# Kernel tuning notes

Hardware: AMD Instinct MI355X
Metric: run time of the kernel (lower is better)

Reference implementation:

```python
"""Hybrid bidirectional encoder trunk (DEPTH layers), run on two request groups with shared weights.

Each layer: h = RMSNorm(x); one combined input projection of h is partitioned into three parallel
head groups: (A) a multi-scale centred pooling mixer (4 channel groups, windows 2/4/8/16),
(B) bidirectional grouped-query self-attention with per-head RMS-normalised q/k and 2-D axial rotary
positions on a GRID_W-wide token grid, swept in 128-query blocks, and (C) 4-head cross-attention into
256 memory tokens. Every group has its own SiLU gate path from the same projection. Gated group outputs
are concatenated, passed through one output projection, RMS-normalised (sandwich norm) and added to x.

Inputs:  x_prompt (BATCH, SEQ, D_MODEL), x_sample (DEC_BATCH, DEC_SEQ, D_MODEL),
         mem_prompt (BATCH, 256, D_MODEL), mem_sample (DEC_BATCH, 256, D_MODEL), per-layer stacked weights.
Outputs: (y_prompt (BATCH, SEQ, D_MODEL), y_sample (DEC_BATCH, DEC_SEQ, D_MODEL)).
"""
import jax, jax.numpy as jnp
from jax import lax
import numpy as np

D_MODEL = 1024
BATCH = 16
SEQ = 2048
DEPTH = 2
DEC_BATCH = 4
DEC_SEQ = 4096

GRID_W = 64
N_MEM = 256
HEAD_DIM = 64
N_HEADS = 8
N_KV_HEADS = 2
ATTN_W = N_HEADS * HEAD_DIM
KV_W = N_KV_HEADS * HEAD_DIM
POOL_W = 256
POOL_WINDOWS = (2, 4, 8, 16)
POOL_GROUP = POOL_W // len(POOL_WINDOWS)
N_XHEADS = 4
XATTN_W = N_XHEADS * HEAD_DIM
MIX_W = POOL_W + ATTN_W + XATTN_W
IN_W = 2 * POOL_W + 2 * ATTN_W + 2 * KV_W + 2 * XATTN_W
Q_BLOCK = 128
ROPE_THETA = 10000.0
ROPE_PAIRS = HEAD_DIM // 4
EPS = 1e-6


def rms_norm(x, g):
    xf = x.astype(jnp.float32)
    y = xf * lax.rsqrt(jnp.mean(xf * xf, axis=-1, keepdims=True) + EPS)
    return (y * g.astype(jnp.float32)).astype(x.dtype)


def axial_rope(T):
    rows = T // GRID_W
    row = jnp.repeat(jnp.arange(rows), GRID_W).astype(jnp.float32)
    col = jnp.tile(jnp.arange(GRID_W), rows).astype(jnp.float32)
    freqs = ROPE_THETA ** (-jnp.arange(ROPE_PAIRS, dtype=jnp.float32) / ROPE_PAIRS)
    ang = jnp.stack([row[:, None] * freqs, col[:, None] * freqs], axis=1)
    return jnp.cos(ang), jnp.sin(ang)


def apply_rope(x, cos, sin):
    B, T, H, D = x.shape
    xr = x.astype(jnp.float32).reshape(B, T, H, 2, 2, ROPE_PAIRS)
    a, b = xr[..., 0, :], xr[..., 1, :]
    c, s = cos[None, :, None], sin[None, :, None]
    out = jnp.stack([a * c - b * s, b * c + a * s], axis=-2)
    return out.reshape(B, T, H, D).astype(x.dtype)


def multiscale_pool(u, pool_w, pool_scale):
    B, T, _ = u.shape
    uf = u.astype(jnp.float32)
    cs = jnp.concatenate([jnp.zeros((B, 1, POOL_W), jnp.float32), jnp.cumsum(uf, axis=1)], axis=1)
    t = jnp.arange(T)
    outs = []
    for g, w in enumerate(POOL_WINDOWS):
        lo = jnp.clip(t - w // 2, 0, T)
        hi = jnp.clip(t + w - w // 2, 0, T)
        sl = slice(g * POOL_GROUP, (g + 1) * POOL_GROUP)
        csg = cs[:, :, sl]
        cnt = (hi - lo).astype(jnp.float32)[None, :, None]
        mean = (jnp.take(csg, hi, axis=1) - jnp.take(csg, lo, axis=1)) / cnt
        d = (mean - uf[:, :, sl]).astype(u.dtype)
        outs.append(jnp.einsum('btc,cd->btd', d, pool_w[g]))
    return jnp.concatenate(outs, axis=-1) * pool_scale


def block_self_attention(q, k, v):
    B, T, H, D = q.shape
    G = H // N_KV_HEADS
    nb = T // Q_BLOCK
    qb = q.reshape(B, nb, Q_BLOCK, N_KV_HEADS, G, D).transpose(1, 0, 2, 3, 4, 5)
    scale = D ** -0.5

    def one_block(qblk):
        s = jnp.einsum('bqkgd,bskd->bkgqs', qblk, k, preferred_element_type=jnp.float32) * scale
        p = jax.nn.softmax(s, axis=-1)
        return jnp.einsum('bkgqs,bskd->bqkgd', p.astype(v.dtype), v)

    o = lax.map(one_block, qb)
    return o.transpose(1, 0, 2, 3, 4, 5).reshape(B, T, H * D)


def memory_attention(q, k, v):
    B, T, XH, D = q.shape
    s = jnp.einsum('bthd,bmhd->bhtm', q, k, preferred_element_type=jnp.float32) * (D ** -0.5)
    p = jax.nn.softmax(s, axis=-1)
    return jnp.einsum('bhtm,bmhd->bthd', p.astype(v.dtype), v).reshape(B, T, XH * D)


SPLITS = [int(i) for i in np.cumsum([POOL_W, POOL_W, ATTN_W, KV_W, KV_W, ATTN_W, XATTN_W])]


def hybrid_layer(x, mem, cos, sin, norm_pre, norm_post, w_in, pool_w, pool_scale,
                 q_norm, k_norm, mem_norm, w_mem_kv, w_out):
    B, T, _ = x.shape
    h = rms_norm(x, norm_pre)
    z = jnp.einsum('btd,de->bte', h, w_in)
    u_pool, g_pool, q, k, v, g_attn, q_x, g_x = jnp.split(z, SPLITS, axis=-1)

    pool_out = multiscale_pool(u_pool, pool_w, pool_scale) * jax.nn.silu(g_pool)

    q = apply_rope(rms_norm(q.reshape(B, T, N_HEADS, HEAD_DIM), q_norm), cos, sin)
    k = apply_rope(rms_norm(k.reshape(B, T, N_KV_HEADS, HEAD_DIM), k_norm), cos, sin)
    v = v.reshape(B, T, N_KV_HEADS, HEAD_DIM)
    attn_out = block_self_attention(q, k, v) * jax.nn.silu(g_attn)

    mh = rms_norm(mem, mem_norm)
    kv_m = jnp.einsum('bmd,de->bme', mh, w_mem_kv)
    k_m, v_m = jnp.split(kv_m, [XATTN_W], axis=-1)
    M = mem.shape[1]
    x_out = memory_attention(q_x.reshape(B, T, N_XHEADS, HEAD_DIM),
                             k_m.reshape(B, M, N_XHEADS, HEAD_DIM),
                             v_m.reshape(B, M, N_XHEADS, HEAD_DIM)) * jax.nn.silu(g_x)

    mix = jnp.concatenate([pool_out, attn_out, x_out], axis=-1)
    y = jnp.einsum('bte,ed->btd', mix, w_out)
    return x + rms_norm(y, norm_post)


def run_trunk(x, mem, norm_pre, norm_post, w_in, pool_w, pool_scale,
              q_norm, k_norm, mem_norm, w_mem_kv, w_out):
    cos, sin = axial_rope(x.shape[1])
    for l in range(DEPTH):
        x = hybrid_layer(x, mem, cos, sin, norm_pre[l], norm_post[l], w_in[l], pool_w[l], pool_scale[l],
                         q_norm[l], k_norm[l], mem_norm[l], w_mem_kv[l], w_out[l])
    return x


def setup_inputs(seed: int = 0) -> dict:
    key = jax.random.key(seed)
    ks = jax.random.split(key, 16)
    f32 = jnp.float32

    def gain(k, shape):
        return 1.0 + 0.02 * jax.random.normal(k, shape, f32)

    return {
        "x_prompt": jax.random.normal(ks[0], (BATCH, SEQ, D_MODEL), f32),
        "x_sample": jax.random.normal(ks[1], (DEC_BATCH, DEC_SEQ, D_MODEL), f32),
        "mem_prompt": jax.random.normal(ks[2], (BATCH, N_MEM, D_MODEL), f32),
        "mem_sample": jax.random.normal(ks[3], (DEC_BATCH, N_MEM, D_MODEL), f32),
        "norm_pre": gain(ks[4], (DEPTH, D_MODEL)),
        "norm_post": gain(ks[5], (DEPTH, D_MODEL)),
        "w_in": jax.random.normal(ks[6], (DEPTH, D_MODEL, IN_W), f32) * D_MODEL ** -0.5,
        "pool_w": jax.random.normal(ks[7], (DEPTH, len(POOL_WINDOWS), POOL_GROUP, POOL_GROUP), f32) * POOL_GROUP ** -0.5,
        "pool_scale": 1.0 + 0.1 * jax.random.normal(ks[8], (DEPTH, POOL_W), f32),
        "q_norm": gain(ks[9], (DEPTH, HEAD_DIM)),
        "k_norm": gain(ks[10], (DEPTH, HEAD_DIM)),
        "mem_norm": gain(ks[11], (DEPTH, D_MODEL)),
        "w_mem_kv": jax.random.normal(ks[12], (DEPTH, D_MODEL, 2 * XATTN_W), f32) * D_MODEL ** -0.5,
        "w_out": jax.random.normal(ks[13], (DEPTH, MIX_W, D_MODEL), f32) * MIX_W ** -0.5,
    }


def reference(x_prompt, x_sample, mem_prompt, mem_sample, norm_pre, norm_post, w_in, pool_w, pool_scale,
              q_norm, k_norm, mem_norm, w_mem_kv, w_out):
    y_prompt = run_trunk(x_prompt, mem_prompt, norm_pre, norm_post, w_in, pool_w, pool_scale,
                         q_norm, k_norm, mem_norm, w_mem_kv, w_out)
    y_sample = run_trunk(x_sample, mem_sample, norm_pre, norm_post, w_in, pool_w, pool_scale,
                         q_norm, k_norm, mem_norm, w_mem_kv, w_out)
    return (y_prompt, y_sample)
```

## Files before the change

kernel.hip:

```cpp
#include <hip/hip_runtime.h>
#include <hip/hip_cooperative_groups.h>
#include <stdint.h>
#include <cstdio>
namespace cg = cooperative_groups;

typedef unsigned short bf16_t;
typedef short bf16x8 __attribute__((ext_vector_type(8)));
typedef float f32x4 __attribute__((ext_vector_type(4)));
typedef float f32x16 __attribute__((ext_vector_type(16)));
typedef unsigned u32x4 __attribute__((ext_vector_type(4)));
typedef unsigned u32x2 __attribute__((ext_vector_type(2)));
typedef __bf16 bf16x2_t __attribute__((ext_vector_type(2)));
typedef float f32x2_t __attribute__((ext_vector_type(2)));
#define DI __device__ __forceinline__

constexpr int NTOK = 49152;
constexpr int NPROMPT = 32768;
constexpr int DM = 1024;
constexpr int INW = 2304;
constexpr int NMEMTOK = 5120;
constexpr int DEPTH = 2;
constexpr float EPS = 1e-6f;
constexpr float L2E = 1.4426950408889634f;

constexpr size_t OFF_H    = 0;
constexpr size_t OFF_Z    = OFF_H + (size_t)NTOK * DM * 2;
constexpr size_t OFF_VT   = OFF_Z + (size_t)NTOK * INW * 2;
constexpr size_t OFF_MIX  = OFF_VT + (size_t)NTOK * 128 * 2;
constexpr size_t OFF_WIN  = OFF_MIX + (size_t)NTOK * DM * 2;
constexpr size_t OFF_WOUT = OFF_WIN + (size_t)DEPTH * INW * DM * 2;
constexpr size_t OFF_WMEM = OFF_WOUT + (size_t)DEPTH * DM * DM * 2;
constexpr size_t OFF_PW   = OFF_WMEM + (size_t)DEPTH * 512 * DM * 2;
constexpr size_t OFF_MH   = OFF_PW + (size_t)DEPTH * 4 * 64 * 64 * 2;
constexpr size_t OFF_KM   = OFF_MH + (size_t)DEPTH * NMEMTOK * DM * 2;
constexpr size_t OFF_VMT  = OFF_KM + (size_t)DEPTH * NMEMTOK * 256 * 2;
constexpr size_t OFF_ROPE = OFF_VMT + (size_t)DEPTH * NMEMTOK * 256 * 2;
constexpr size_t OFF_BAR  = OFF_ROPE + 64 * 16 * 2 * 4;
constexpr size_t BAR_BYTES = 3456 * 4;
constexpr size_t WS_TOTAL = OFF_BAR + BAR_BYTES;

struct Params {
    const float* x_prompt; const float* x_sample; const float* mem_prompt; const float* mem_sample;
    const float* norm_pre; const float* norm_post; const float* w_in; const float* pool_w; const float* pool_scale;
    const float* q_norm; const float* k_norm; const float* mem_norm; const float* w_mem_kv; const float* w_out;
    float* out; unsigned char* ws;
    int phase_begin; int phase_end;
};

DI unsigned pk_bf16(float a, float b) {
    f32x2_t v = {a, b};
    bf16x2_t r = __builtin_convertvector(v, bf16x2_t);
    return __builtin_bit_cast(unsigned, r);
}
DI int opaque_tid() { int t = threadIdx.x; asm volatile("" : "+v"(t)); return t; }
DI void lds_barrier() { asm volatile("s_waitcnt lgkmcnt(0)\n\ts_barrier" ::: "memory"); }
DI float bflo(unsigned u) { return __uint_as_float(u << 16); }
DI float bfhi(unsigned u) { return __uint_as_float(u & 0xffff0000u); }
template <int CTRL> DI float dppf(float v) { return __uint_as_float(__builtin_amdgcn_update_dpp(0u, __float_as_uint(v), CTRL, 0xf, 0xf, true)); }
DI float x16_add(float v) { auto r = __builtin_amdgcn_permlane16_swap(__float_as_uint(v), __float_as_uint(v), false, false); return __uint_as_float(r[0]) + __uint_as_float(r[1]); }
DI float x32_add(float v) { auto r = __builtin_amdgcn_permlane32_swap(__float_as_uint(v), __float_as_uint(v), false, false); return __uint_as_float(r[0]) + __uint_as_float(r[1]); }
DI float x16_max(float v) { auto r = __builtin_amdgcn_permlane16_swap(__float_as_uint(v), __float_as_uint(v), false, false); return fmaxf(__uint_as_float(r[0]), __uint_as_float(r[1])); }
DI float x32_max(float v) { auto r = __builtin_amdgcn_permlane32_swap(__float_as_uint(v), __float_as_uint(v), false, false); return fmaxf(__uint_as_float(r[0]), __uint_as_float(r[1])); }
DI float wave_sum(float v) {
    v += dppf<0xB1>(v); v += dppf<0x4E>(v); v += dppf<0x141>(v); v += dppf<0x140>(v);
    v = x16_add(v); v = x32_add(v);
    return v;
}
DI float wave_max(float v) {
    v = fmaxf(v, dppf<0xB1>(v)); v = fmaxf(v, dppf<0x4E>(v)); v = fmaxf(v, dppf<0x141>(v)); v = fmaxf(v, dppf<0x140>(v));
    v = x16_max(v); v = x32_max(v);
    return v;
}
DI float xhalf_max(float v) {
    auto r = __builtin_amdgcn_permlane32_swap(__float_as_uint(v), __float_as_uint(v), false, false);
    return fmaxf(__uint_as_float(r[0]), __uint_as_float(r[1]));
}
DI float silu_f(float x) { return x * __builtin_amdgcn_rcpf(1.0f + __builtin_amdgcn_exp2f(-x * L2E)); }
DI f32x4 mfma16(bf16x8 a, bf16x8 b, f32x4 c) { return __builtin_amdgcn_mfma_f32_16x16x32_bf16(a, b, c, 0, 0, 0); }
DI f32x16 mfma32(bf16x8 a, bf16x8 b, f32x16 c) { return __builtin_amdgcn_mfma_f32_32x32x16_bf16(a, b, c, 0, 0, 0); }

DI void transpose_tile(const float* __restrict__ src, int ldn, bf16_t* __restrict__ dst, int ldk, int k0, int n0, unsigned char* smem) {
    float* tile = (float*)smem;
    const int tid = opaque_tid();
    __syncthreads();
#pragma unroll
    for (int i = 0; i < 2; ++i) {
        const int id = tid + 512 * i, r = id >> 4, c4 = id & 15;
        const f32x4 v = *(const f32x4*)(src + (size_t)(k0 + r) * ldn + n0 + c4 * 4);
        tile[r * 65 + c4 * 4 + 0] = v[0]; tile[r * 65 + c4 * 4 + 1] = v[1]; tile[r * 65 + c4 * 4 + 2] = v[2]; tile[r * 65 + c4 * 4 + 3] = v[3];
    }
    __syncthreads();
    {
        const int n = tid >> 3, kc = tid & 7;
        float v[8];
#pragma unroll
        for (int j = 0; j < 8; ++j) v[j] = tile[(kc * 8 + j) * 65 + n];
        u32x4 o; o.x = pk_bf16(v[0], v[1]); o.y = pk_bf16(v[2], v[3]); o.z = pk_bf16(v[4], v[5]); o.w = pk_bf16(v[6], v[7]);
        *(u32x4*)(dst + (size_t)(n0 + n) * ldk + k0 + kc * 8) = o;
    }
}

struct RowIn { f32x4 v[4]; };
DI RowIn rms_row_load(const float* __restrict__ src, int lane) {
    RowIn r;
#pragma unroll
    for (int j = 0; j < 2; ++j) { r.v[2 * j] = *(const f32x4*)(src + j * 512 + lane * 8); r.v[2 * j + 1] = *(const f32x4*)(src + j * 512 + lane * 8 + 4); }
    return r;
}
DI void rms_row_finish(const RowIn& in, const float* __restrict__ g, bf16_t* __restrict__ dst, int lane) {
    f32x4 v[4]; float ss = 0.f;
#pragma unroll
    for (int j = 0; j < 4; ++j) { v[j] = in.v[j]; ss += v[j][0] * v[j][0] + v[j][1] * v[j][1] + v[j][2] * v[j][2] + v[j][3] * v[j][3]; }
    ss = wave_sum(ss);
    const float r = rsqrtf(ss * (1.0f / 1024.0f) + EPS);
#pragma unroll
    for (int j = 0; j < 2; ++j) {
        const f32x4 g0 = *(const f32x4*)(g + j * 512 + lane * 8), g1 = *(const f32x4*)(g + j * 512 + lane * 8 + 4);
        const f32x4 a = v[2 * j], b = v[2 * j + 1];
        u32x4 o;
        o.x = pk_bf16(a[0] * r * g0[0], a[1] * r * g0[1]); o.y = pk_bf16(a[2] * r * g0[2], a[3] * r * g0[3]);
        o.z = pk_bf16(b[0] * r * g1[0], b[1] * r * g1[1]); o.w = pk_bf16(b[2] * r * g1[2], b[3] * r * g1[3]);
        *(u32x4*)(dst + j * 512 + lane * 8) = o;
    }
}

DI void rope_entry(int idx, float* table) {
    const int n = idx >> 4, pp = idx & 15;
    double fd = 1.0;
    for (int i = 0; i < pp; ++i) fd *= 0.5623413251903491;
    const float f = (float)fd;
    const float a = (float)n * f;
    double r = (double)a;
    const double k = rint(r * 0.15915494309189535);
    r -= k * 6.283185307179586;
    const double r2 = r * r;
    double sn = r, cs = 1.0, ts = r, tc = 1.0;
    for (int i = 1; i <= 16; ++i) {
        tc = -tc * r2 / (double)((2 * i - 1) * (2 * i));
        ts = -ts * r2 / (double)((2 * i) * (2 * i + 1));
        cs += tc; sn += ts;
    }
    table[idx * 2] = (float)cs; table[idx * 2 + 1] = (float)sn;
}

struct EpiArgs {
    bf16_t* C;
    bf16_t* VT;
    const float* qn; const float* kn; const float* rope;
};

DI int g8_lds_byte(int r, int c) { const int st = (r >> 4) * 2 + (c >> 5), rr = r & 15, cc = c & 31, ob = rr * 64 + cc * 2; return st * 1024 + (ob ^ (((ob >> 9) & 1) << 5)); }
DI void g8_stage_rc(int b, int& R, int& C) { const int st = b >> 10, sb = b & 1023, swz = sb ^ (((sb >> 9) & 1) << 5); R = (st >> 1) * 16 + (swz >> 6); C = (st & 1) * 32 + ((swz & 63) >> 1); }

DI const unsigned char* uniform_ptr(const void* p) {
    const unsigned long long v = (unsigned long long)p;
    const unsigned lo = __builtin_amdgcn_readfirstlane((unsigned)v), hi = __builtin_amdgcn_readfirstlane((unsigned)(v >> 32));
    return (const unsigned char*)(((unsigned long long)hi << 32) | lo);
}
// ... 291 lines not shown
    EXP2F(s1, 10); if (DO_QK) { n1 = mfma32(kb2, qf[2], n1); }
    EXP2F(s1, 12); if (DO_QK) { n0 = mfma32(ka3, qf[3], n0); }
    EXP2F(s1, 14); if (DO_QK) { n1 = mfma32(kb3, qf[3], n1); } pc[3] = PACK8(s1, 8); PIN1(pc[3]);
    lsum += rs;

}
template <bool DO_PV, bool DO_QK, bool FIXM>
DI void attn_step(f32x16& s0, f32x16& s1, f32x16& n0, f32x16& n1, const bf16x8 (&pp)[4], bf16x8 (&pc)[4],
                  f32x16& o0, f32x16& o1, float& m, float& lsum, const bf16x8 (&qf)[4],
                  const unsigned char* kp, const unsigned char* vp, int k_off, int kswz, int v_off, int vswz, int h) {
    if (FIXM) { attn_step_fix<DO_PV, DO_QK>(s0, s1, n0, n1, pp, pc, o0, o1, m, lsum, qf, kp, vp, k_off, kswz, v_off, vswz, h); return; }
    bf16x8 va0, vb0, va1, vb1, va2, vb2, va3, vb3, ka0, kb0, ka1, kb1, ka2, kb2, ka3, kb3;
    if (DO_PV) { va0 = VFRAG(0, 0); vb0 = VFRAG(0, 1); va1 = VFRAG(1, 0); vb1 = VFRAG(1, 1); }
    float mx = s0[0];
    if (DO_PV) o0 = mfma32(va0, pp[0], o0);
    if (!FIXM) mx = max8(s0, 0, mx);
    SB_();
    if (DO_PV) { o1 = mfma32(vb0, pp[0], o1); va2 = VFRAG(2, 0); vb2 = VFRAG(2, 1); }
    if (!FIXM) mx = max8(s0, 8, mx);
    SB_();
    if (DO_PV) { o0 = mfma32(va1, pp[1], o0); va3 = VFRAG(3, 0); vb3 = VFRAG(3, 1); }
    if (!FIXM) mx = max8(s1, 0, mx);
    SB_();
    if (DO_PV) o1 = mfma32(vb1, pp[1], o1);
    bool need = false; float alpha = 1.0f;
    if (!FIXM) {
        mx = max8(s1, 8, mx);
        mx = xhalf_max(mx);
        need = mx > m + 8.0f;
        const float mnew = need ? mx : m;
        alpha = __builtin_amdgcn_exp2f(m - mnew);
        m = mnew;
    }
    const float mb = m;
    float rs = 0.f; f32x2_t rs2 = {0.f, 0.f};
    SB_();
    if (DO_PV) o0 = mfma32(va2, pp[2], o0);
    if (DO_QK) { ka0 = KFRAG(0, 0); kb0 = KFRAG(0, 1); }
    EXPQ(s0, 0);
    SB_();
    if (DO_PV) o1 = mfma32(vb2, pp[2], o1);
    if (DO_QK) { ka1 = KFRAG(1, 0); kb1 = KFRAG(1, 1); }
    EXPQ(s0, 4);
    SB_();
    if (DO_PV) o0 = mfma32(va3, pp[3], o0);
    EXPQ(s0, 8);
    SB_();
    if (DO_PV) o1 = mfma32(vb3, pp[3], o1);
    EXPQ(s0, 12);
    SB_();
    if (DO_QK) { n0 = mfma32(ka0, qf[0], (f32x16){0.f, 0.f, 0.f, 0.f, 0.f, 0.f, 0.f, 0.f, 0.f, 0.f, 0.f, 0.f, 0.f, 0.f, 0.f, 0.f}); ka2 = KFRAG(2, 0); kb2 = KFRAG(2, 1); }
    EXPQ(s1, 0);
    SB_();
    if (DO_QK) { n1 = mfma32(kb0, qf[0], (f32x16){0.f, 0.f, 0.f, 0.f, 0.f, 0.f, 0.f, 0.f, 0.f, 0.f, 0.f, 0.f, 0.f, 0.f, 0.f, 0.f}); ka3 = KFRAG(3, 0); kb3 = KFRAG(3, 1); }
    EXPQ(s1, 4);
    SB_();
    if (DO_QK) n0 = mfma32(ka1, qf[1], n0);
    EXPQ(s1, 8);
    SB_();
    if (DO_QK) n1 = mfma32(kb1, qf[1], n1);
    EXPQ(s1, 12);
    SB_();
    if (DO_QK) n0 = mfma32(ka2, qf[2], n0);
    pc[0] = PACK8(s0, 0);
    SB_();
    if (DO_QK) n1 = mfma32(kb2, qf[2], n1);
    pc[1] = PACK8(s0, 8);
    SB_();
    if (DO_QK) n0 = mfma32(ka3, qf[3], n0);
    pc[2] = PACK8(s1, 0);
    SB_();
    if (DO_QK) n1 = mfma32(kb3, qf[3], n1);
    pc[3] = PACK8(s1, 8);
    if (FIXM) lsum += rs2.x + rs2.y; else lsum = lsum * alpha + rs;
    SB_();
    if (!FIXM) {
        if (__builtin_amdgcn_ballot_w64(need)) {
#pragma unroll
            for (int i = 0; i < 16; ++i) { o0[i] *= alpha; o1[i] *= alpha; }
        }
    }
}

template <bool FIXM>
DI void attn_item(const bf16_t* __restrict__ Q, int ldq, const bf16_t* __restrict__ K, int ldk, const bf16_t* __restrict__ VT, int ldv,
                  int nkeys, bf16_t* __restrict__ O, const bf16_t* __restrict__ G, unsigned char* smem, float mfix) {
    const int tid = opaque_tid(), lane = tid & 63, wave = tid >> 6;
    const int r = lane & 31, h = lane >> 5;
    bf16x8 qf[4];
    {
        const bf16_t* qp = Q + (size_t)(wave * 32 + r) * ldq + h * 8;
#pragma unroll
        for (int ks = 0; ks < 4; ++ks) qf[ks] = *(const bf16x8*)(qp + ks * 16);
    }
    const int lrow = tid >> 3, lc = tid & 7;
    const bf16_t* Kg = K + (size_t)lrow * ldk + lc * 8;
    const bf16_t* Vg = VT + (size_t)lrow * ldv + lc * 8;
    const int st_off = lrow * 128 + ((lc ^ ((lrow >> 1) & 7)) << 4);
    const int pr = (r & ~12) | ((r & 4) << 1) | ((r & 8) >> 1);
    const int kswz = (pr >> 1) & 7, vswz = (r >> 1) & 7;
    const int k_off = pr * 128, v_off = r * 128;
    const int nt = nkeys >> 6;

    f32x16 o0, o1, sa0, sa1, sb0, sb1;
#pragma unroll
    for (int i = 0; i < 16; ++i) { o0[i] = 0.f; o1[i] = 0.f; }
    float m = FIXM ? mfix : -1e30f, lsum = 0.f;
    bf16x8 pa[4], pb[4];

    u32x4 rk, rv;
#define A_LOAD(U) { const int kt_ = ((U) + 2 < nt) ? (U) + 2 : nt - 1; rk = *(const u32x4*)(Kg + (size_t)(kt_ * 64) * ldk); rv = *(const u32x4*)(Vg + (U) * 64); }
#define A_STORE(OFF) { *(u32x4*)(smem + (OFF) + st_off) = rk; *(u32x4*)(smem + (OFF) + 8192 + st_off) = rv; }
    rk = *(const u32x4*)(Kg); rv = *(const u32x4*)(Kg + (size_t)64 * ldk);
    __syncthreads();
    A_STORE(16384);
    A_LOAD(0);
    A_STORE(0);
    A_LOAD(1);
    lds_barrier();
    {
        const unsigned char* kp = smem + 16384;
        sa0 = mfma32(KFRAG(0, 0), qf[0], (f32x16){0.f, 0.f, 0.f, 0.f, 0.f, 0.f, 0.f, 0.f, 0.f, 0.f, 0.f, 0.f, 0.f, 0.f, 0.f, 0.f});
        sa1 = mfma32(KFRAG(0, 1), qf[0], (f32x16){0.f, 0.f, 0.f, 0.f, 0.f, 0.f, 0.f, 0.f, 0.f, 0.f, 0.f, 0.f, 0.f, 0.f, 0.f, 0.f});
#pragma unroll
        for (int ks = 1; ks < 4; ++ks) { sa0 = mfma32(KFRAG(ks, 0), qf[ks], sa0); sa1 = mfma32(KFRAG(ks, 1), qf[ks], sa1); }
    }
    attn_step<false, true, FIXM>(sa0, sa1, sb0, sb1, pb, pa, o0, o1, m, lsum, qf, smem + 16384 + 8192, smem, k_off, kswz, v_off, vswz, h);
    lds_barrier();
    for (int t = 1; t < nt - 1; t += 2) {
        A_STORE(16384);
        A_LOAD(t + 1);
        SB_();
        attn_step<true, true, FIXM>(sb0, sb1, sa0, sa1, pa, pb, o0, o1, m, lsum, qf, smem, smem + 8192, k_off, kswz, v_off, vswz, h);
        lds_barrier();
        A_STORE(0);
        A_LOAD(t + 2);
        SB_();
        attn_step<true, true, FIXM>(sa0, sa1, sb0, sb1, pb, pa, o0, o1, m, lsum, qf, smem + 16384, smem + 16384 + 8192, k_off, kswz, v_off, vswz, h);
        lds_barrier();
    }
    A_STORE(16384);
    const bf16_t* gp = G + (size_t)(wave * 32 + r) * INW + 4 * h;
    u32x2 gga[4], ggb[4];
#pragma unroll
    for (int gq = 0; gq < 4; ++gq) { gga[gq] = *(const u32x2*)(gp + 8 * gq); ggb[gq] = *(const u32x2*)(gp + 32 + 8 * gq); }
    SB_();
    attn_step<true, false, FIXM>(sb0, sb1, sa0, sa1, pa, pb, o0, o1, m, lsum, qf, smem, smem + 8192, k_off, kswz, v_off, vswz, h);
    lds_barrier();
    {
        const unsigned char* vp = smem + 16384 + 8192;
#pragma unroll
        for (int kk = 0; kk < 4; ++kk) { o0 = mfma32(VFRAG(kk, 0), pb[kk], o0); o1 = mfma32(VFRAG(kk, 1), pb[kk], o1); }
    }
#undef A_LOAD
#undef A_STORE
    const float lt = x32_add(lsum);
    const float inv = 1.0f / lt;
    bf16_t* op = O + (size_t)(wave * 32 + r) * 1024 + 4 * h;
#pragma unroll
    for (int gq = 0; gq < 4; ++gq) {
        {
            const u32x2 gg = gga[gq];
            u32x2 w;
            w.x = pk_bf16(o0[4 * gq] * inv * bflo(gg.x), o0[4 * gq + 1] * inv * bfhi(gg.x));
            w.y = pk_bf16(o0[4 * gq + 2] * inv * bflo(gg.y), o0[4 * gq + 3] * inv * bfhi(gg.y));
            *(u32x2*)(op + 8 * gq) = w;
        }
        {
            const u32x2 gg = ggb[gq];
            u32x2 w;
            w.x = pk_bf16(o1[4 * gq] * inv * bflo(gg.x), o1[4 * gq + 1] * inv * bfhi(gg.x));
            w.y = pk_bf16(o1[4 * gq + 2] * inv * bflo(gg.y), o1[4 * gq + 3] * inv * bfhi(gg.y));
            *(u32x2*)(op + 32 + 8 * gq) = w;
        }
    }
}

DI void cross_item(const bf16_t* __restrict__ Q, const bf16_t* __restrict__ K, const bf16_t* __restrict__ VT,
                   bf16_t* __restrict__ O, const bf16_t* __restrict__ G, unsigned char* smem) {
    const int tid = opaque_tid(), lane = tid & 63, wave = tid >> 6;
    const int r = lane & 31, h = lane >> 5;
    bf16x8 qf[4];
    {
        const bf16_t* qp = Q + (size_t)(wave * 32 + r) * INW + h * 8;
#pragma unroll
        for (int ks = 0; ks < 4; ++ks) qf[ks] = *(const bf16x8*)(qp + ks * 16);
    }
    const int lrow = tid >> 3, lc = tid & 7;
    const int st_off = lrow * 128 + ((lc ^ ((lrow >> 1) & 7)) << 4);
    {
        u32x4 kk[4], vv[4];
#pragma unroll
        for (int i = 0; i < 4; ++i) { kk[i] = *(const u32x4*)(K + (size_t)(lrow + 64 * i) * 256 + lc * 8); vv[i] = *(const u32x4*)(VT + (size_t)lrow * 256 + (i * 8 + lc) * 8); }
        __syncthreads();
#pragma unroll
        for (int i = 0; i < 4; ++i) { *(u32x4*)(smem + i * 16384 + st_off) = kk[i]; *(u32x4*)(smem + i * 16384 + 8192 + st_off) = vv[i]; }
    }
    const bf16_t* gp = G + (size_t)(wave * 32 + r) * INW + 4 * h;
    u32x2 gga[4], ggb[4];
#pragma unroll
    for (int gq = 0; gq < 4; ++gq) { gga[gq] = *(const u32x2*)(gp + 8 * gq); ggb[gq] = *(const u32x2*)(gp + 32 + 8 * gq); }
    __syncthreads();
    const int pr = (r & ~12) | ((r & 4) << 1) | ((r & 8) >> 1);
    const int kswz = (pr >> 1) & 7, vswz = (r >> 1) & 7;
    const int k_off = pr * 128, v_off = r * 128;
    f32x16 o0, o1;
#pragma unroll
    for (int i = 0; i < 16; ++i) { o0[i] = 0.f; o1[i] = 0.f; }
    float m = -1e30f, lsum = 0.f;
#pragma unroll 1
    for (int kt = 0; kt < 4; ++kt) {
        const unsigned char* kp = smem + kt * 16384;
        const unsigned char* vp = kp + 8192;
        f32x16 s0, s1;
        s0 = mfma32(KFRAG(0, 0), qf[0], (f32x16){0.f, 0.f, 0.f, 0.f, 0.f, 0.f, 0.f, 0.f, 0.f, 0.f, 0.f, 0.f, 0.f, 0.f, 0.f, 0.f});
        s1 = mfma32(KFRAG(0, 1), qf[0], (f32x16){0.f, 0.f, 0.f, 0.f, 0.f, 0.f, 0.f, 0.f, 0.f, 0.f, 0.f, 0.f, 0.f, 0.f, 0.f, 0.f});
#pragma unroll
        for (int ks = 1; ks < 4; ++ks) { s0 = mfma32(KFRAG(ks, 0), qf[ks], s0); s1 = mfma32(KFRAG(ks, 1), qf[ks], s1); }
        float mx = s0[0];
        mx = max8(s0, 0, mx); mx = max8(s0, 8, mx); mx = max8(s1, 0, mx); mx = max8(s1, 8, mx);
        mx = xhalf_max(mx);
        const float mnew = fmaxf(m, mx);
        const float alpha = __builtin_amdgcn_exp2f(m - mnew);
        m = mnew;
        const float mb = mnew;
        float rs = 0.f;
#pragma unroll
        for (int i = 0; i < 16; ++i) { s0[i] = __builtin_amdgcn_exp2f(s0[i] - mb); s1[i] = __builtin_amdgcn_exp2f(s1[i] - mb); rs += s0[i] + s1[i]; }
        lsum = lsum * alpha + rs;
#pragma unroll
        for (int i = 0; i < 16; ++i) { o0[i] *= alpha; o1[i] *= alpha; }
        bf16x8 pf[4];
        pf[0] = PACK8(s0, 0); pf[1] = PACK8(s0, 8); pf[2] = PACK8(s1, 0); pf[3] = PACK8(s1, 8);
#pragma unroll
        for (int kk2 = 0; kk2 < 4; ++kk2) { o0 = mfma32(VFRAG(kk2, 0), pf[kk2], o0); o1 = mfma32(VFRAG(kk2, 1), pf[kk2], o1); }
    }
    const float lt = x32_add(lsum);
    const float inv = 1.0f / lt;
    bf16_t* op = O + (size_t)(wave * 32 + r) * 1024 + 4 * h;
#pragma unroll
    for (int gq = 0; gq < 4; ++gq) {
        {
            const u32x2 gg = gga[gq];
            u32x2 w;
            w.x = pk_bf16(o0[4 * gq] * inv * bflo(gg.x), o0[4 * gq + 1] * inv * bfhi(gg.x));
            w.y = pk_bf16(o0[4 * gq + 2] * inv * bflo(gg.y), o0[4 * gq + 3] * inv * bfhi(gg.y));
            *(u32x2*)(op + 8 * gq) = w;
        }
        {
            const u32x2 gg = ggb[gq];
            u32x2 w;
            w.x = pk_bf16(o1[4 * gq] * inv * bflo(gg.x), o1[4 * gq + 1] * inv * bfhi(gg.x));
            w.y = pk_bf16(o1[4 * gq + 2] * inv * bflo(gg.y), o1[4 * gq + 3] * inv * bfhi(gg.y));
            *(u32x2*)(op + 32 + 8 * gq) = w;
        }
    }
}

DI void pool_item(const bf16_t* __restrict__ Z, const bf16_t* __restrict__ PWT, const float* __restrict__ pscale, bf16_t* __restrict__ MIX,
                  int tokg0, unsigned char* smem) {
    const int tid = opaque_tid(), lane = tid & 63, wave = tid >> 6;
    const int T = (tokg0 < NPROMPT) ? 2048 : 4096;
    const int t0 = tokg0 & (T - 1);
    constexpr int RS = 528;
    const int g = wave & 3, half = 1 << g;
    const int r16 = lane & 15, q4 = lane >> 4;
    const bf16_t* pw = PWT + (size_t)g * 4096 + r16 * 64 + q4 * 8;
    bf16x8 wfr[4][2]; f32x4 psr[4]; u32x2 ggr[2][4];
#pragma unroll
    for (int fi = 0; fi < 4; ++fi) {
        psr[fi] = *(const f32x4*)(pscale + g * 64 + fi * 16 + 4 * q4);
#pragma unroll
        for (int ks = 0; ks < 2; ++ks) wfr[fi][ks] = *(const bf16x8*)(pw + fi * 16 * 64 + ks * 32);
#pragma unroll
        for (int t2 = 0; t2 < 2; ++t2) ggr[t2][fi] = *(const u32x2*)(Z + ((size_t)tokg0 + ((wave >> 2) * 2 + t2) * 16 + r16) * INW + 256 + g * 64 + fi * 16 + 4 * q4);
    }
    __syncthreads();
    for (int id = tid; id < 80 * 32; id += 512) {
        const int rr = id >> 5, c = id & 31;
        const int t = t0 - 8 + rr;
        u32x4 v = (u32x4){0u, 0u, 0u, 0u};
        if (t >= 0 && t < T) v = *(const u32x4*)(Z + (size_t)(tokg0 - 8 + rr) * INW + c * 8);
        *(u32x4*)(smem + rr * RS + c * 16) = v;
    }
    __syncthreads();
    {
        const int th = wave >> 2;
        bf16x8 df[2][2];
#pragma unroll
        for (int t2 = 0; t2 < 2; ++t2)
#pragma unroll
            for (int ks = 0; ks < 2; ++ks) {
                const int tl = (th * 2 + t2) * 16 + r16, t = t0 + tl;
                const int lo = max(t - half, 0), hi = min(t + half, T);
                const float icnt = 1.0f / (float)(hi - lo);
                float s[8];
#pragma unroll
                for (int j = 0; j < 8; ++j) s[j] = 0.f;
                const unsigned char* bp = smem + (tl + 8 - half) * RS + (g * 64 + ks * 32 + q4 * 8) * 2;
                for (int j = 0; j < 2 * half; ++j) {
                    const u32x4 v = *(const u32x4*)(bp + j * RS);
                    s[0] += bflo(v.x); s[1] += bfhi(v.x); s[2] += bflo(v.y); s[3] += bfhi(v.y);
                    s[4] += bflo(v.z); s[5] += bfhi(v.z); s[6] += bflo(v.w); s[7] += bfhi(v.w);
                }
                const u32x4 c = *(const u32x4*)(bp + half * RS);
                u32x4 o;
                o.x = pk_bf16(s[0] * icnt - bflo(c.x), s[1] * icnt - bfhi(c.x));
                o.y = pk_bf16(s[2] * icnt - bflo(c.y), s[3] * icnt - bfhi(c.y));
                o.z = pk_bf16(s[4] * icnt - bflo(c.z), s[5] * icnt - bfhi(c.z));
                o.w = pk_bf16(s[6] * icnt - bflo(c.w), s[7] * icnt - bfhi(c.w));
                df[t2][ks] = __builtin_bit_cast(bf16x8, o);
            }
        f32x4 acc[4][2];
#pragma unroll
        for (int i = 0; i < 4; ++i)
#pragma unroll
            for (int j = 0; j < 2; ++j) acc[i][j] = (f32x4){0.f, 0.f, 0.f, 0.f};
#pragma unroll
        for (int fi = 0; fi < 4; ++fi)
#pragma unroll
            for (int ks = 0; ks < 2; ++ks) {
                const bf16x8 wf = wfr[fi][ks];
#pragma unroll
                for (int t2 = 0; t2 < 2; ++t2) acc[fi][t2] = mfma16(wf, df[t2][ks], acc[fi][t2]);
            }
#pragma unroll
        for (int t2 = 0; t2 < 2; ++t2) {
            const size_t tok = (size_t)tokg0 + (th * 2 + t2) * 16 + r16;
#pragma unroll
            for (int fi = 0; fi < 4; ++fi) {
                const int n = g * 64 + fi * 16 + 4 * q4;
                const f32x4 ps = psr[fi];
                const u32x2 gg = ggr[t2][fi];
                u32x2 w;
                w.x = pk_bf16(acc[fi][t2][0] * ps[0] * bflo(gg.x), acc[fi][t2][1] * ps[1] * bfhi(gg.x));
                w.y = pk_bf16(acc[fi][t2][2] * ps[2] * bflo(gg.y), acc[fi][t2][3] * ps[3] * bfhi(gg.y));
                *(u32x2*)(MIX + tok * 1024 + n) = w;
            }
        }
// ... 129 lines not shown
    const int nb = gridDim.x, bid = blockIdx.x;
    if (threadIdx.x == 0) xb_words = make_uint4(0u, 0u, 0u, 0u);
    __syncthreads();
    XcdBarrier xb = xcd_barrier_post((unsigned*)(p.ws + OFF_BAR), (volatile LAS unsigned*)&xb_words);
    if (p.phase_end > 1000) grid.sync();
    for (int ph = p.phase_begin; ph < p.phase_end; ++ph) {
        unsigned char* ws = p.ws;
        bf16_t* H = (bf16_t*)(ws + OFF_H);
        bf16_t* Z = (bf16_t*)(ws + OFF_Z);
        bf16_t* VT = (bf16_t*)(ws + OFF_VT);
        bf16_t* MIX = (bf16_t*)(ws + OFF_MIX);
        bf16_t* WIN = (bf16_t*)(ws + OFF_WIN);
        bf16_t* WOUT = (bf16_t*)(ws + OFF_WOUT);
        bf16_t* WMEM = (bf16_t*)(ws + OFF_WMEM);
        bf16_t* PW = (bf16_t*)(ws + OFF_PW);
        bf16_t* MH = (bf16_t*)(ws + OFF_MH);
        bf16_t* KM = (bf16_t*)(ws + OFF_KM);
        bf16_t* VMT = (bf16_t*)(ws + OFF_VMT);
        float* ROPE = (float*)(ws + OFF_ROPE);
        if (ph == 0) {
            for (int i = bid; i < 1928; i += nb) {
                if (i < 1152) { const int l = i / 576, j = i % 576, kt = j / 36, ntile = j % 36;
                    transpose_tile(p.w_in + (size_t)l * DM * INW, INW, WIN + (size_t)l * INW * DM, DM, kt * 64, ntile * 64, smem);
                } else if (i < 1664) { const int ii = i - 1152, l = ii / 256, j = ii % 256, kt = j / 16, ntile = j % 16;
                    transpose_tile(p.w_out + (size_t)l * DM * DM, DM, WOUT + (size_t)l * DM * DM, DM, kt * 64, ntile * 64, smem);
                } else if (i < 1920) { const int ii = i - 1664, l = ii / 128, j = ii % 128, kt = j / 8, ntile = j % 8;
                    transpose_tile(p.w_mem_kv + (size_t)l * DM * 512, 512, WMEM + (size_t)l * 512 * DM, DM, kt * 64, ntile * 64, smem);
                } else { const int ii = i - 1920;
                    transpose_tile(p.pool_w + (size_t)ii * 4096, 64, PW + (size_t)ii * 4096, 64, 0, 0, smem);
                }
            }
            {
                const int tid = opaque_tid(), lane = tid & 63, wave = tid >> 6;
                constexpr int NR = NTOK + 2 * NMEMTOK;
                auto desc = [&](int i, const float*& src, const float*& g, bf16_t*& dst) {
                    if (i < NTOK) { src = (i < NPROMPT) ? p.x_prompt + (size_t)i * DM : p.x_sample + (size_t)(i - NPROMPT) * DM; g = p.norm_pre; dst = H + (size_t)i * DM; }
                    else { const int ii = i - NTOK, l = ii / NMEMTOK, mt = ii % NMEMTOK;
                           src = (mt < 4096) ? p.mem_prompt + (size_t)mt * DM : p.mem_sample + (size_t)(mt - 4096) * DM; g = p.mem_norm + l * DM; dst = MH + ((size_t)l * NMEMTOK + mt) * DM; }
                };
                int i = bid * 8 + wave;
                if (i < NR) {
                    const float *s, *g; bf16_t* d; desc(i, s, g, d);
                    RowIn cur = rms_row_load(s, lane);
                    for (; i < NR; i += nb * 8) {
                        const int in = (i + nb * 8 < NR) ? i + nb * 8 : NR - 1;
                        const float *s2, *g2; bf16_t* d2; desc(in, s2, g2, d2);
                        const RowIn nxt = rms_row_load(s2, lane);
                        rms_row_finish(cur, g, d, lane);
                        cur = nxt; g = g2; d = d2;
                    }
                }
            }
            { const int tid = opaque_tid(); for (int i = bid * 512 + tid; i < 1024; i += nb * 512) rope_entry(i, ROPE); }
        } else {
            const int l = (ph - 1) >> 2, sub = (ph - 1) & 3;
            if (sub == 0) {
                EpiArgs e; e.C = Z; e.VT = VT; e.qn = p.q_norm + l * 64; e.kn = p.k_norm + l * 64; e.rope = ROPE;
                const bf16_t* Wl = WIN + (size_t)l * INW * DM;
                EpiArgs e2; e2.C = KM + (size_t)l * NMEMTOK * 256; e2.VT = VMT + (size_t)l * NMEMTOK * 256; e2.qn = nullptr; e2.kn = nullptr; e2.rope = nullptr;
                const bf16_t* Wm = WMEM + (size_t)l * 512 * DM;
                const bf16_t* Am = MH + (size_t)l * NMEMTOK * DM;
                auto tile1 = [&](int i, const bf16_t*& ta, const bf16_t*& tb, int& tm0, int& tn0) {
                    if (i < 1728) {
                        const int j = i >> 3, mg = j / 72, rem = j % 72;
                        tm0 = ((i & 7) * 24 + mg * 8 + (rem & 7)) * 256; tn0 = (rem >> 3) * 256; ta = H; tb = Wl;
                    } else { const int j = i - 1728; tm0 = (j >> 1) * 256; tn0 = (j & 1) * 256; ta = Am; tb = Wm; }
                };
                bool pre = false;
                for (int i = bid; i < 1728 + 40; i += nb) {
                    const bf16_t *ta, *tb, *na = nullptr, *nbp = nullptr; int tm0, tn0, xm = 0, xn = 0;
                    tile1(i, ta, tb, tm0, tn0);
                    if (i + nb < 1728 + 40) tile1(i + nb, na, nbp, xm, xn);
                    const bool nperm = (i + nb < 1728) ? !(xn >= 512 && xn < 1152) : (xn == 0);
                    if (i < 1728) gemm_tile<0>(ta, tb, tm0, tn0, e, smem, pre, na, nbp, xm, xn, nperm);
                    else gemm_tile<2>(ta, tb, tm0, tn0, e2, smem, pre, na, nbp, xm, xn, nperm);
                    pre = (na != nullptr);
                }
            } else if (sub == 1) {
                const int lane = opaque_tid() & 63;
                float gq = fabsf(p.q_norm[l * 64 + lane]), gk = fabsf(p.k_norm[l * 64 + lane]);
                gq = wave_max(gq); gk = wave_max(gk);
                const float mfix = 8.0f * gq * gk * 1.02f * L2E;
                const bool fixm = mfix < 28.0f;
                for (int i = bid; i < 3072; i += nb) {
                    if (i < 1536) {
                        int b, kvh, j, T; size_t tok0, vtb;
                        if (i < 512) { const int R = i >> 8, ip = i & 255, grp = ip & 7; j = R * 32 + (ip >> 3); b = grp >> 1; kvh = grp & 1; T = 4096;
                            tok0 = (size_t)NPROMPT + (size_t)b * 4096; vtb = (size_t)NPROMPT * 128 + ((size_t)(b * 2 + kvh) * 64) * 4096; }
                        else { const int ii = i - 512, R = ii >> 8, ip = ii & 255, grp = R * 8 + (ip & 7); j = ip >> 3; b = grp >> 1; kvh = grp & 1; T = 2048;
                            tok0 = (size_t)b * 2048; vtb = ((size_t)(b * 2 + kvh) * 64) * 2048; }
                        const int qblk = j >> 2, head = kvh * 4 + (j & 3);
                        const size_t q0 = tok0 + (size_t)qblk * 256;
                        if (fixm) attn_item<true>(Z + q0 * INW + 512 + head * 64, INW, Z + tok0 * INW + 1024 + kvh * 64, INW, VT + vtb, T, T,
                                  MIX + q0 * 1024 + 256 + head * 64, Z + q0 * INW + 1280 + head * 64, smem, mfix);
                        else attn_item<false>(Z + q0 * INW + 512 + head * 64, INW, Z + tok0 * INW + 1024 + kvh * 64, INW, VT + vtb, T, T,
                                  MIX + q0 * 1024 + 256 + head * 64, Z + q0 * INW + 1280 + head * 64, smem, 0.f);
                    } else if (i < 2304) {
                        const int ii = i - 1536, qb = ii >> 2, hx = ii & 3;
                        const size_t q0 = (size_t)qb * 256;
                        const int b = (q0 < NPROMPT) ? (int)(q0 >> 11) : 16 + (int)((q0 - NPROMPT) >> 12);
cross_item(Z + q0 * INW + 1792 + hx * 64, KM + ((size_t)l * NMEMTOK + (size_t)b * 256) * 256 + hx * 64,
                                   VMT + (size_t)l * NMEMTOK * 256 + ((size_t)(b * 4 + hx) * 64) * 256,
                                   MIX + q0 * 1024 + 768 + hx * 64, Z + q0 * INW + 2048 + hx * 64, smem);
                    } else {
                        pool_item(Z, PW + (size_t)l * 4 * 4096, p.pool_scale + l * 256, MIX, (i - 2304) * 64, smem);
                    }
                }
            } else if (sub == 2) {
                EpiArgs e; e.C = H; e.VT = nullptr; e.qn = nullptr; e.kn = nullptr; e.rope = nullptr;
                const bf16_t* Wl = WOUT + (size_t)l * DM * DM;
                auto tile2 = [&](int i, int& tm0, int& tn0) {
                    const int j = i >> 3, mg = j >> 5, rem = j & 31;
                    tm0 = ((i & 7) * 24 + mg * 8 + (rem & 7)) * 256; tn0 = (rem >> 3) * 256;
                };
                bool pre = false;
                for (int i = bid; i < 768; i += nb) {
                    int tm0, tn0, xm = 0, xn = 0; tile2(i, tm0, tn0);
                    const bool more = (i + nb < 768);
                    if (more) tile2(i + nb, xm, xn);
                    gemm_tile<1>(MIX, Wl, tm0, tn0, e, smem, pre, more ? MIX : nullptr, Wl, xm, xn, true);
                    pre = more;
                }
            } else {
                const bool last = (l == DEPTH - 1);
                auto xsrc = [&](int i) -> const float* {
                    return (l == 0) ? ((i < NPROMPT) ? p.x_prompt + (size_t)i * DM : p.x_sample + (size_t)(i - NPROMPT) * DM) : p.out + (size_t)i * DM; };
                const int tid = opaque_tid(), lane = tid & 63, wave = tid >> 6;
                int i = bid * 8 + wave;
                if (i < NTOK) {
                    PostIn cur = post_row_load(xsrc(i), H + (size_t)i * DM, lane);
                    for (; i < NTOK; i += nb * 8) {
                        const int in = (i + nb * 8 < NTOK) ? i + nb * 8 : i;
                        const PostIn nxt = post_row_load(xsrc(in), H + (size_t)in * DM, lane);
                        post_row_finish(cur, H + (size_t)i * DM, p.norm_post + l * DM, p.norm_pre + (last ? l : l + 1) * DM, p.out + (size_t)i * DM, last, lane);
                        cur = nxt;
                    }
                }
            }
        }
        if (ph + 1 < p.phase_end) xcd_barrier(xb);
    }
}

extern "C" void kernel_launch(void* const* d_in, const int* in_sizes, int n_in, void* d_out, int out_size, void* d_ws, size_t ws_size,
                              hipStream_t stream) {
    static int grid_blocks = 0;
    if (!grid_blocks) {
        int dev = 0, cus = 0, per_cu = 0;
        hipGetDevice(&dev);
        hipDeviceGetAttribute(&cus, hipDeviceAttributeMultiprocessorCount, dev);
        hipOccupancyMaxActiveBlocksPerMultiprocessor(&per_cu, fwd_megakernel, 512, 0);
        if (per_cu > 1) per_cu = 1;
        if (per_cu < 1) per_cu = 1;
        grid_blocks = cus * per_cu;
    }
    Params p{};
    p.x_prompt = (const float*)d_in[0]; p.x_sample = (const float*)d_in[1]; p.mem_prompt = (const float*)d_in[2]; p.mem_sample = (const float*)d_in[3];
    p.norm_pre = (const float*)d_in[4]; p.norm_post = (const float*)d_in[5]; p.w_in = (const float*)d_in[6]; p.pool_w = (const float*)d_in[7];
    p.pool_scale = (const float*)d_in[8]; p.q_norm = (const float*)d_in[9]; p.k_norm = (const float*)d_in[10]; p.mem_norm = (const float*)d_in[11];
    p.w_mem_kv = (const float*)d_in[12]; p.w_out = (const float*)d_in[13];
    p.out = (float*)d_out; p.ws = (unsigned char*)d_ws;
    p.phase_begin = 0; p.phase_end = 1 + 4 * DEPTH;
    if (ws_size < WS_TOTAL) { fprintf(stderr, "workspace too small: %zu < %zu\n", ws_size, (size_t)WS_TOTAL); return; }
    hipMemsetAsync((unsigned char*)d_ws + OFF_BAR, 0, BAR_BYTES, stream);
    void* args[] = {&p};
    hipError_t e = hipLaunchCooperativeKernel((void*)fwd_megakernel, dim3(grid_blocks), dim3(512), args, 0, stream);
    if (e != hipSuccess) fprintf(stderr, "cooperative launch failed: %s (grid %d)\n", hipGetErrorString(e), grid_blocks);
}
```

Baseline: 1.681 ms.

## Prefetch next attention item's Q/K/V during tail and widen gated output stores

The attention sweep now loads the next work item's Q fragments and first K/V tiles into registers while finishing the current item, removing the startup load latency and one full barrier per item. The mixer phase is split into three separate loops (self-attention, cross-attention, pooling) instead of one interleaved index space. Gate loads and output stores are widened to 16-byte accesses, using permlane32 swaps to rearrange lanes. This adds register pressure from the prefetch struct and changes load balancing across blocks because of the split loops.

After: 1.667 ms. About the same (-0.9%).

```diff
diff --git a/kernel.hip b/kernel.hip
--- a/kernel.hip
+++ b/kernel.hip
@@ -74,6 +74,16 @@
 DI float xhalf_max(float v) {
     auto r = __builtin_amdgcn_permlane32_swap(__float_as_uint(v), __float_as_uint(v), false, false);
     return fmaxf(__uint_as_float(r[0]), __uint_as_float(r[1]));
+}
+DI void swap32(unsigned& a, unsigned& b) { auto r = __builtin_amdgcn_permlane32_swap(a, b, false, false); a = r[0]; b = r[1]; }
+DI u32x4 o_pair_wide(const f32x16& ov, int gqA, float inv, u32x4 gw) {
+    unsigned gax = gw.x, gay = gw.y, gbx = gw.z, gby = gw.w;
+    swap32(gax, gbx); swap32(gay, gby);
+    const int a = 4 * gqA, b = a + 4;
+    unsigned ax = pk_bf16(ov[a] * inv * bflo(gax), ov[a + 1] * inv * bfhi(gax)), ay = pk_bf16(ov[a + 2] * inv * bflo(gay), ov[a + 3] * inv * bfhi(gay));
+    unsigned bx = pk_bf16(ov[b] * inv * bflo(gbx), ov[b + 1] * inv * bfhi(gbx)), by = pk_bf16(ov[b + 2] * inv * bflo(gby), ov[b + 3] * inv * bfhi(gby));
+    swap32(ax, bx); swap32(ay, by);
+    return (u32x4){ax, ay, bx, by};
 }
 DI float silu_f(float x) { return x * __builtin_amdgcn_rcpf(1.0f + __builtin_amdgcn_exp2f(-x * L2E)); }
 DI f32x4 mfma16(bf16x8 a, bf16x8 b, f32x4 c) { return __builtin_amdgcn_mfma_f32_16x16x32_bf16(a, b, c, 0, 0, 0); }
@@ -531,17 +541,26 @@
     }
 }
 
+struct AttnPre { bf16x8 q[4]; u32x4 k0, k1, s0k, s0v; };
+DI void attn_prefetch(AttnPre& pre, const bf16_t* __restrict__ Q, const bf16_t* __restrict__ K, const bf16_t* __restrict__ VT, int ldv, int tid) {
+    const int lane = tid & 63, wave = tid >> 6, r = lane & 31, h = lane >> 5, lrow = tid >> 3, lc = tid & 7;
+    const bf16_t* qp = Q + (size_t)(wave * 32 + r) * INW + h * 8;
+#pragma unroll
+    for (int ks = 0; ks < 4; ++ks) pre.q[ks] = *(const bf16x8*)(qp + ks * 16);
+    const bf16_t* Kg = K + (size_t)lrow * INW + lc * 8;
+    pre.k0 = *(const u32x4*)(Kg); pre.k1 = *(const u32x4*)(Kg + (size_t)64 * INW); pre.s0k = *(const u32x4*)(Kg + (size_t)128 * INW);
+    pre.s0v = *(const u32x4*)(VT + (size_t)lrow * ldv + lc * 8);
+}
+
 template <bool FIXM>
 DI void attn_item(const bf16_t* __restrict__ Q, int ldq, const bf16_t* __restrict__ K, int ldk, const bf16_t* __restrict__ VT, int ldv,
-                  int nkeys, bf16_t* __restrict__ O, const bf16_t* __restrict__ G, unsigned char* smem, float mfix) {
+                  int nkeys, bf16_t* __restrict__ O, const bf16_t* __restrict__ G, unsigned char* smem, float mfix,
+                  AttnPre& pre, const bf16_t* __restrict__ nQ, const bf16_t* __restrict__ nK, const bf16_t* __restrict__ nVT, int nldv) {
     const int tid = opaque_tid(), lane = tid & 63, wave = tid >> 6;
     const int r = lane & 31, h = lane >> 5;
     bf16x8 qf[4];
-    {
-        const bf16_t* qp = Q + (size_t)(wave * 32 + r) * ldq + h * 8;
-#pragma unroll
-        for (int ks = 0; ks < 4; ++ks) qf[ks] = *(const bf16x8*)(qp + ks * 16);
-    }
+#pragma unroll
+    for (int ks = 0; ks < 4; ++ks) qf[ks] = pre.q[ks];
     const int lrow = tid >> 3, lc = tid & 7;
     const bf16_t* Kg = K + (size_t)lrow * ldk + lc * 8;
     const bf16_t* Vg = VT + (size_t)lrow * ldv + lc * 8;
@@ -560,11 +579,9 @@
     u32x4 rk, rv;
 #define A_LOAD(U) { const int kt_ = ((U) + 2 < nt) ? (U) + 2 : nt - 1; rk = *(const u32x4*)(Kg + (size_t)(kt_ * 64) * ldk); rv = *(const u32x4*)(Vg + (U) * 64); }
 #define A_STORE(OFF) { *(u32x4*)(smem + (OFF) + st_off) = rk; *(u32x4*)(smem + (OFF) + 8192 + st_off) = rv; }
-    rk = *(const u32x4*)(Kg); rv = *(const u32x4*)(Kg + (size_t)64 * ldk);
-    __syncthreads();
-    A_STORE(16384);
-    A_LOAD(0);
-    A_STORE(0);
+    lds_barrier();
+    *(u32x4*)(smem + 16384 + st_off) = pre.k0; *(u32x4*)(smem + 16384 + 8192 + st_off) = pre.k1;
+    *(u32x4*)(smem + st_off) = pre.s0k; *(u32x4*)(smem + 8192 + st_off) = pre.s0v;
     A_LOAD(1);
     lds_barrier();
     {
@@ -589,10 +606,11 @@
         lds_barrier();
     }
     A_STORE(16384);
-    const bf16_t* gp = G + (size_t)(wave * 32 + r) * INW + 4 * h;
-    u32x2 gga[4], ggb[4];
-#pragma unroll
-    for (int gq = 0; gq < 4; ++gq) { gga[gq] = *(const u32x2*)(gp + 8 * gq); ggb[gq] = *(const u32x2*)(gp + 32 + 8 * gq); }
+    const bf16_t* gp = G + (size_t)(wave * 32 + r) * INW + 8 * h;
+    u32x4 gw[4];
+#pragma unroll
+    for (int pp = 0; pp < 4; ++pp) gw[pp] = *(const u32x4*)(gp + 16 * pp);
+    attn_prefetch(pre, nQ, nK, nVT, nldv, tid);
     SB_();
     attn_step<true, false, FIXM>(sb0, sb1, sa0, sa1, pa, pb, o0, o1, m, lsum, qf, smem, smem + 8192, k_off, kswz, v_off, vswz, h);
     lds_barrier();
@@ -605,24 +623,11 @@
 #undef A_STORE
     const float lt = x32_add(lsum);
     const float inv = 1.0f / lt;
-    bf16_t* op = O + (size_t)(wave * 32 + r) * 1024 + 4 * h;
-#pragma unroll
-    for (int gq = 0; gq < 4; ++gq) {
-        {
-            const u32x2 gg = gga[gq];
-            u32x2 w;
-            w.x = pk_bf16(o0[4 * gq] * inv * bflo(gg.x), o0[4 * gq + 1] * inv * bfhi(gg.x));
-            w.y = pk_bf16(o0[4 * gq + 2] * inv * bflo(gg.y), o0[4 * gq + 3] * inv * bfhi(gg.y));
-            *(u32x2*)(op + 8 * gq) = w;
-        }
-        {
-            const u32x2 gg = ggb[gq];
-            u32x2 w;
-            w.x = pk_bf16(o1[4 * gq] * inv * bflo(gg.x), o1[4 * gq + 1] * inv * bfhi(gg.x));
-            w.y = pk_bf16(o1[4 * gq + 2] * inv * bflo(gg.y), o1[4 * gq + 3] * inv * bfhi(gg.y));
-            *(u32x2*)(op + 32 + 8 * gq) = w;
-        }
-    }
+    bf16_t* op = O + (size_t)(wave * 32 + r) * 1024 + 8 * h;
+    *(u32x4*)(op) = o_pair_wide(o0, 0, inv, gw[0]);
+    *(u32x4*)(op + 16) = o_pair_wide(o0, 2, inv, gw[1]);
+    *(u32x4*)(op + 32) = o_pair_wide(o1, 0, inv, gw[2]);
+    *(u32x4*)(op + 48) = o_pair_wide(o1, 2, inv, gw[3]);
 }
 
 DI void cross_item(const bf16_t* __restrict__ Q, const bf16_t* __restrict__ K, const bf16_t* __restrict__ VT,
@@ -645,10 +650,10 @@
 #pragma unroll
         for (int i = 0; i < 4; ++i) { *(u32x4*)(smem + i * 16384 + st_off) = kk[i]; *(u32x4*)(smem + i * 16384 + 8192 + st_off) = vv[i]; }
     }
-    const bf16_t* gp = G + (size_t)(wave * 32 + r) * INW + 4 * h;
-    u32x2 gga[4], ggb[4];
-#pragma unroll
-    for (int gq = 0; gq < 4; ++gq) { gga[gq] = *(const u32x2*)(gp + 8 * gq); ggb[gq] = *(const u32x2*)(gp + 32 + 8 * gq); }
+    const bf16_t* gp = G + (size_t)(wave * 32 + r) * INW + 8 * h;
+    u32x4 gw[4];
+#pragma unroll
+    for (int pp = 0; pp < 4; ++pp) gw[pp] = *(const u32x4*)(gp + 16 * pp);
     __syncthreads();
     const int pr = (r & ~12) | ((r & 4) << 1) | ((r & 8) >> 1);
     const int kswz = (pr >> 1) & 7, vswz = (r >> 1) & 7;
@@ -686,24 +691,11 @@
     }
     const float lt = x32_add(lsum);
     const float inv = 1.0f / lt;
-    bf16_t* op = O + (size_t)(wave * 32 + r) * 1024 + 4 * h;
-#pragma unroll
-    for (int gq = 0; gq < 4; ++gq) {
-        {
-            const u32x2 gg = gga[gq];
-            u32x2 w;
-            w.x = pk_bf16(o0[4 * gq] * inv * bflo(gg.x), o0[4 * gq + 1] * inv * bfhi(gg.x));
-            w.y = pk_bf16(o0[4 * gq + 2] * inv * bflo(gg.y), o0[4 * gq + 3] * inv * bfhi(gg.y));
-            *(u32x2*)(op + 8 * gq) = w;
-        }
-        {
-            const u32x2 gg = ggb[gq];
-            u32x2 w;
-            w.x = pk_bf16(o1[4 * gq] * inv * bflo(gg.x), o1[4 * gq + 1] * inv * bfhi(gg.x));
-            w.y = pk_bf16(o1[4 * gq + 2] * inv * bflo(gg.y), o1[4 * gq + 3] * inv * bfhi(gg.y));
-            *(u32x2*)(op + 32 + 8 * gq) = w;
-        }
-    }
+    bf16_t* op = O + (size_t)(wave * 32 + r) * 1024 + 8 * h;
+    *(u32x4*)(op) = o_pair_wide(o0, 0, inv, gw[0]);
+    *(u32x4*)(op + 16) = o_pair_wide(o0, 2, inv, gw[1]);
+    *(u32x4*)(op + 32) = o_pair_wide(o1, 0, inv, gw[2]);
+    *(u32x4*)(op + 48) = o_pair_wide(o1, 2, inv, gw[3]);
 }
 
 DI void pool_item(const bf16_t* __restrict__ Z, const bf16_t* __restrict__ PWT, const float* __restrict__ pscale, bf16_t* __restrict__ MIX,
@@ -999,30 +991,40 @@
                 gq = wave_max(gq); gk = wave_max(gk);
                 const float mfix = 8.0f * gq * gk * 1.02f * L2E;
                 const bool fixm = mfix < 28.0f;
-                for (int i = bid; i < 3072; i += nb) {
-                    if (i < 1536) {
-                        int b, kvh, j, T; size_t tok0, vtb;
+                {
+                    auto sdec = [&](int i, const bf16_t*& q, const bf16_t*& k, const bf16_t*& vt, int& T, bf16_t*& o, const bf16_t*& g) {
+                        int b, kvh, j; size_t tok0, vtb;
                         if (i < 512) { const int R = i >> 8, ip = i & 255, grp = ip & 7; j = R * 32 + (ip >> 3); b = grp >> 1; kvh = grp & 1; T = 4096;
                             tok0 = (size_t)NPROMPT + (size_t)b * 4096; vtb = (size_t)NPROMPT * 128 + ((size_t)(b * 2 + kvh) * 64) * 4096; }
                         else { const int ii = i - 512, R = ii >> 8, ip = ii & 255, grp = R * 8 + (ip & 7); j = ip >> 3; b = grp >> 1; kvh = grp & 1; T = 2048;
                             tok0 = (size_t)b * 2048; vtb = ((size_t)(b * 2 + kvh) * 64) * 2048; }
                         const int qblk = j >> 2, head = kvh * 4 + (j & 3);
                         const size_t q0 = tok0 + (size_t)qblk * 256;
-                        if (fixm) attn_item<true>(Z + q0 * INW + 512 + head * 64, INW, Z + tok0 * INW + 1024 + kvh * 64, INW, VT + vtb, T, T,
-                                  MIX + q0 * 1024 + 256 + head * 64, Z + q0 * INW + 1280 + head * 64, smem, mfix);
-                        else attn_item<false>(Z + q0 * INW + 512 + head * 64, INW, Z + tok0 * INW + 1024 + kvh * 64, INW, VT + vtb, T, T,
-                                  MIX + q0 * 1024 + 256 + head * 64, Z + q0 * INW + 1280 + head * 64, smem, 0.f);
-                    } else if (i < 2304) {
-                        const int ii = i - 1536, qb = ii >> 2, hx = ii & 3;
-                        const size_t q0 = (size_t)qb * 256;
-                        const int b = (q0 < NPROMPT) ? (int)(q0 >> 11) : 16 + (int)((q0 - NPROMPT) >> 12);
-cross_item(Z + q0 * INW + 1792 + hx * 64, KM + ((size_t)l * NMEMTOK + (size_t)b * 256) * 256 + hx * 64,
-                                   VMT + (size_t)l * NMEMTOK * 256 + ((size_t)(b * 4 + hx) * 64) * 256,
-                                   MIX + q0 * 1024 + 768 + hx * 64, Z + q0 * INW + 2048 + hx * 64, smem);
-                    } else {
-                        pool_item(Z, PW + (size_t)l * 4 * 4096, p.pool_scale + l * 256, MIX, (i - 2304) * 64, smem);
+                        q = Z + q0 * INW + 512 + head * 64; k = Z + tok0 * INW + 1024 + kvh * 64; vt = VT + vtb;
+                        o = MIX + q0 * 1024 + 256 + head * 64; g = Z + q0 * INW + 1280 + head * 64;
+                    };
+                    if (bid < 1536) {
+                        AttnPre pre;
+                        { const bf16_t *q, *k, *vt, *g; bf16_t* o; int T; sdec(bid, q, k, vt, T, o, g); attn_prefetch(pre, q, k, vt, T, opaque_tid()); }
+                        __builtin_amdgcn_s_waitcnt(0x0F70);
+                        for (int i = bid; i < 1536; i += nb) {
+                            const bf16_t *q, *k, *vt, *g, *nq, *nk, *nvt, *ng; bf16_t *o, *no; int T, nT;
+                            sdec(i, q, k, vt, T, o, g);
+                            sdec((i + nb < 1536) ? i + nb : i, nq, nk, nvt, nT, no, ng);
+                            if (fixm) attn_item<true>(q, INW, k, INW, vt, T, T, o, g, smem, mfix, pre, nq, nk, nvt, nT);
+                            else attn_item<false>(q, INW, k, INW, vt, T, T, o, g, smem, 0.f, pre, nq, nk, nvt, nT);
+                        }
                     }
                 }
+                for (int i = bid; i < 768; i += nb) {
+                    const int qb = i >> 2, hx = i & 3;
+                    const size_t q0 = (size_t)qb * 256;
+                    const int b = (q0 < NPROMPT) ? (int)(q0 >> 11) : 16 + (int)((q0 - NPROMPT) >> 12);
+                    cross_item(Z + q0 * INW + 1792 + hx * 64, KM + ((size_t)l * NMEMTOK + (size_t)b * 256) * 256 + hx * 64,
+                               VMT + (size_t)l * NMEMTOK * 256 + ((size_t)(b * 4 + hx) * 64) * 256,
+                               MIX + q0 * 1024 + 768 + hx * 64, Z + q0 * INW + 2048 + hx * 64, smem);
+                }
+                for (int i = bid; i < 768; i += nb) pool_item(Z, PW + (size_t)l * 4 * 4096, p.pool_scale + l * 256, MIX, i * 64, smem);
             } else if (sub == 2) {
                 EpiArgs e; e.C = H; e.VT = nullptr; e.qn = nullptr; e.kn = nullptr; e.rope = nullptr;
                 const bf16_t* Wl = WOUT + (size_t)l * DM * DM;
```
